# Optimization experiments

Hardware: AMD Instinct MI355X
Metric: run time of the kernel (lower is better)

## Reference

```python
import math
import jax, jax.numpy as jnp
from jax import lax

D_MODEL = 2048
BATCH = 4
SEQ = 4096
DEPTH = 2

GRID_W = 64
CTX_LEN = 256
ATTN_WIDTH = D_MODEL // 2
DA_HEAD_DIM = 128
DA_HEADS = ATTN_WIDTH // (2 * DA_HEAD_DIM)
SSM_WIDTH = D_MODEL // 4
SSM_GROUP = 16
SSM_GROUPS = SSM_WIDTH // SSM_GROUP
SSM_STATE = 64
FOURIER_WIDTH = D_MODEL - ATTN_WIDTH - SSM_WIDTH
FOURIER_HEADS = 4
FOURIER_GROUP = FOURIER_WIDTH // FOURIER_HEADS
MIX_WIDTH = ATTN_WIDTH + SSM_WIDTH + FOURIER_WIDTH
IN_WIDTH = 3 * ATTN_WIDTH + SSM_WIDTH + FOURIER_WIDTH
D_FF = -(-8 * D_MODEL // (3 * 256)) * 256
N_MOD = 6
Q_BLOCK = 128
ROPE_BASE = 10000.0
ROPE_PAIRS = DA_HEAD_DIM // 4
NORM_EPS = 1e-6
SUBLN_EPS = 1e-5
DT_MIN = 1e-3
DT_MAX = 1e-1
C_SCALE = 0.5


def rmsnorm(x, g, eps=NORM_EPS):
    xf = x.astype(jnp.float32)
    y = xf * lax.rsqrt(jnp.mean(xf * xf, axis=-1, keepdims=True) + eps)
    return (y * g.astype(jnp.float32)).astype(x.dtype)


def rope_tables(n_tokens):
    rows = n_tokens // GRID_W
    r = jnp.broadcast_to(jnp.arange(rows, dtype=jnp.float32)[:, None], (rows, GRID_W)).reshape(-1)
    col = jnp.broadcast_to(jnp.arange(GRID_W, dtype=jnp.float32)[None, :], (rows, GRID_W)).reshape(-1)
    inv = ROPE_BASE ** (-jnp.arange(ROPE_PAIRS, dtype=jnp.float32) / ROPE_PAIRS)
    ang = jnp.stack([r[:, None] * inv, col[:, None] * inv], axis=1)
    return jnp.cos(ang), jnp.sin(ang)


def apply_rope2d(x, cos, sin):
    b, t, h, m, d = x.shape
    xf = x.astype(jnp.float32).reshape(b, t, h, m, 2, 2, ROPE_PAIRS)
    x1, x2 = xf[..., 0, :], xf[..., 1, :]
    cs = cos[None, :, None, None]
    sn = sin[None, :, None, None]
    out = jnp.stack([x1 * cs - x2 * sn, x2 * cs + x1 * sn], axis=-2)
    return out.reshape(b, t, h, m, d).astype(x.dtype)


def diff_attend(q, k, v, lam):
    s = jnp.einsum('bqhcd,bkhcd->bhcqk', q, k).astype(jnp.float32) * (DA_HEAD_DIM ** -0.5)
    p = jax.nn.softmax(s, axis=-1)
    a = p[:, :, 0] - lam * p[:, :, 1]
    return jnp.einsum('bhqk,bkhe->bqhe', a.astype(v.dtype), v)


def diff_attention(q, k, v, qc, kc, vc, lam_q1, lam_k1, lam_q2, lam_k2, g_subln, lam_init, cos, sin, need_ctx):
    f32 = jnp.float32
    b, t = q.shape[:2]
    lam = (jnp.exp(jnp.sum(lam_q1.astype(f32) * lam_k1.astype(f32)))
           - jnp.exp(jnp.sum(lam_q2.astype(f32) * lam_k2.astype(f32))) + lam_init)
    q = apply_rope2d(q, cos, sin)
    k = apply_rope2d(k, cos, sin)
    k_all = jnp.concatenate([kc, k], axis=1)
    v_all = jnp.concatenate([vc, v], axis=1)
    nq = t // Q_BLOCK
    qb = q.reshape(b, nq, Q_BLOCK, DA_HEADS, 2, DA_HEAD_DIM).swapaxes(0, 1)
    o = lax.map(lambda blk: diff_attend(blk, k_all, v_all, lam), qb)
    o = o.swapaxes(0, 1).reshape(b, t, DA_HEADS, 2 * DA_HEAD_DIM)

    def finish(o_):
        return (rmsnorm(o_, g_subln, SUBLN_EPS) * (1.0 - lam_init)).reshape(o_.shape[0], o_.shape[1], ATTN_WIDTH)

    out = finish(o)
    out_c = finish(diff_attend(qc, kc, vc, lam)) if need_ctx else None
    return out, out_c


def _scan_combine(left, right):
    a1, b1 = left
    a2, b2 = right
    return a1 * a2, a2 * b1 + b2


def linear_recurrence(a_bar, bu, reverse):
    a_full = jnp.broadcast_to(a_bar, bu.shape)
    return lax.associative_scan(_scan_combine, (a_full, bu), reverse=reverse, axis=1)[1]


def s5_bidirectional(u, uc, a_re, a_im, log_dt, b_re, b_im, c_re, c_im, d_skip, w_glu, b_glu, need_ctx):
    f32 = jnp.float32
    bsz, t = u.shape[:2]
    ug = u.astype(f32).reshape(bsz, t, SSM_GROUPS, SSM_GROUP)
    ucg = uc.astype(f32).reshape(bsz, uc.shape[1], SSM_GROUPS, SSM_GROUP)
    dsk = d_skip.astype(f32).reshape(SSM_GROUPS, SSM_GROUP)
    y = dsk * ug
    yc = dsk * ucg if need_ctx else None
    u_cplx = ug.astype(jnp.complex64)
    uc_cplx = ucg.astype(jnp.complex64)
    for direction in range(2):
        rev = direction == 1
        lam_a = lax.complex(a_re[direction].astype(f32), a_im[direction].astype(f32))
        dt = jnp.exp(log_dt[direction].astype(f32))[:, None]
        a_bar = jnp.exp(lam_a * dt)
        b_bar = ((a_bar - 1.0) / lam_a)[:, :, None] * lax.complex(b_re[direction].astype(f32), b_im[direction].astype(f32))
        c_mat = lax.complex(c_re[direction].astype(f32), c_im[direction].astype(f32))
        h_ctx = linear_recurrence(a_bar, jnp.einsum('btgh,gph->btgp', uc_cplx, b_bar), rev)
        h0 = h_ctx[:, 0] if rev else h_ctx[:, -1]
        bu = jnp.einsum('btgh,gph->btgp', u_cplx, b_bar)
        edge = -1 if rev else 0
        bu = bu.at[:, edge].add(a_bar * h0)
        h = linear_recurrence(a_bar, bu, rev)
        y = y + jnp.real(jnp.einsum('btgp,ghp->btgh', h, c_mat))
        if need_ctx:
            yc = yc + jnp.real(jnp.einsum('btgp,ghp->btgh', h_ctx, c_mat))

    def glu(yy):
        g = jax.nn.gelu(yy.reshape(yy.shape[0], yy.shape[1], SSM_WIDTH))
        return g * jax.nn.sigmoid(g @ w_glu.astype(f32) + b_glu.astype(f32))

    out = glu(y).astype(u.dtype)
    out_c = glu(yc).astype(uc.dtype) if need_ctx else None
    return out, out_c


def fourier_mix(u, w_four, b_four):
    bsz, t = u.shape[:2]
    ug = u.astype(jnp.float32).reshape(bsz, t, FOURIER_HEADS, FOURIER_GROUP)
    mixed = jnp.real(jnp.fft.fft2(ug, axes=(1, 3), norm='ortho')).astype(u.dtype)
    out = jnp.einsum('btgc,gcd->btgd', mixed, w_four) + b_four
    return out.reshape(bsz, t, FOURIER_WIDTH)


def split_in(z):
    b, t = z.shape[:2]
    q = z[..., :ATTN_WIDTH].reshape(b, t, DA_HEADS, 2, DA_HEAD_DIM)
    k = z[..., ATTN_WIDTH:2 * ATTN_WIDTH].reshape(b, t, DA_HEADS, 2, DA_HEAD_DIM)
    v = z[..., 2 * ATTN_WIDTH:3 * ATTN_WIDTH].reshape(b, t, DA_HEADS, 2 * DA_HEAD_DIM)
    u_ssm = z[..., 3 * ATTN_WIDTH:3 * ATTN_WIDTH + SSM_WIDTH]
    u_four = z[..., 3 * ATTN_WIDTH + SSM_WIDTH:]
    return q, k, v, u_ssm, u_four


def swiglu(h, w_gate, w_up, w_down):
    return (jax.nn.silu(h @ w_gate) * (h @ w_up)) @ w_down


def setup_inputs(seed: int = 0) -> dict:
    key = jax.random.key(seed)
    ks = jax.random.split(key, 32)
    f32 = jnp.float32
    L, D, G, P, H = DEPTH, D_MODEL, SSM_GROUPS, SSM_STATE, SSM_GROUP

    def nrm(k, shape, scale):
        return jax.random.normal(k, shape, f32) * scale

    n_idx = jnp.arange(P, dtype=f32)
    return {
        'x': nrm(ks[0], (BATCH, SEQ, D), 1.0),
        'c': nrm(ks[1], (BATCH, D), 1.0),
        'ctx': nrm(ks[2], (BATCH, CTX_LEN, D), 1.0),
        'c_ctx': nrm(ks[3], (D,), 1.0),
        'w_mod': nrm(ks[4], (L, D, N_MOD * D), D ** -0.5),
        'b_mod': nrm(ks[5], (L, N_MOD * D), 0.01),
        'g_mix_pre': 1.0 + nrm(ks[6], (L, D), 0.02),
        'g_mix_post': 1.0 + nrm(ks[7], (L, D), 0.02),
        'g_ffn_pre': 1.0 + nrm(ks[8], (L, D), 0.02),
        'g_ffn_post': 1.0 + nrm(ks[9], (L, D), 0.02),
        'w_in': nrm(ks[10], (L, D, IN_WIDTH), D ** -0.5),
        'w_out': nrm(ks[11], (L, MIX_WIDTH, D), MIX_WIDTH ** -0.5),
        'lam_q1': nrm(ks[12], (L, DA_HEAD_DIM), 0.1),
        'lam_k1': nrm(ks[13], (L, DA_HEAD_DIM), 0.1),
        'lam_q2': nrm(ks[14], (L, DA_HEAD_DIM), 0.1),
        'lam_k2': nrm(ks[15], (L, DA_HEAD_DIM), 0.1),
        'g_subln': 1.0 + nrm(ks[16], (L, 2 * DA_HEAD_DIM), 0.02),
        'ssm_a_re': -0.5 + nrm(ks[17], (L, 2, G, P), 0.01),
        'ssm_a_im': math.pi * n_idx + nrm(ks[18], (L, 2, G, P), 0.01),
        'ssm_log_dt': jax.random.uniform(ks[19], (L, 2, G), f32, minval=math.log(DT_MIN), maxval=math.log(DT_MAX)),
        'ssm_b_re': nrm(ks[20], (L, 2, G, P, H), (2 * H) ** -0.5),
        'ssm_b_im': nrm(ks[21], (L, 2, G, P, H), (2 * H) ** -0.5),
        'ssm_c_re': nrm(ks[22], (L, 2, G, H, P), C_SCALE),
        'ssm_c_im': nrm(ks[23], (L, 2, G, H, P), C_SCALE),
        'ssm_d': nrm(ks[24], (L, SSM_WIDTH), 1.0),
        'w_glu': nrm(ks[25], (L, SSM_WIDTH, SSM_WIDTH), SSM_WIDTH ** -0.5),
        'b_glu': nrm(ks[26], (L, SSM_WIDTH), 0.01),
        'w_four': nrm(ks[27], (L, FOURIER_HEADS, FOURIER_GROUP, FOURIER_GROUP), FOURIER_GROUP ** -0.5),
        'b_four': nrm(ks[28], (L, FOURIER_HEADS, FOURIER_GROUP), 0.01),
        'w_gate': nrm(ks[29], (L, D, D_FF), D ** -0.5),
        'w_up': nrm(ks[30], (L, D, D_FF), D ** -0.5),
        'w_down': nrm(ks[31], (L, D_FF, D), D_FF ** -0.5),
    }


def reference(x, c, ctx, c_ctx, w_mod, b_mod, g_mix_pre, g_mix_post, g_ffn_pre, g_ffn_post, w_in, w_out,
              lam_q1, lam_k1, lam_q2, lam_k2, g_subln, ssm_a_re, ssm_a_im, ssm_log_dt, ssm_b_re, ssm_b_im,
              ssm_c_re, ssm_c_im, ssm_d, w_glu, b_glu, w_four, b_four, w_gate, w_up, w_down):
    n_tok = x.shape[1]
    cos, sin = rope_tables(n_tok)
    xl, xc = x, ctx
    for l in range(DEPTH):
        need_ctx = l < DEPTH - 1
        lam_init = 0.8 - 0.6 * math.exp(-0.3 * l)
        m = (jax.nn.silu(c) @ w_mod[l] + b_mod[l]).reshape(c.shape[0], 1, N_MOD, D_MODEL)
        mc = (jax.nn.silu(c_ctx) @ w_mod[l] + b_mod[l]).reshape(1, 1, N_MOD, D_MODEL)

        h = rmsnorm(xl, g_mix_pre[l]) * (1.0 + m[:, :, 1]) + m[:, :, 0]
        hc = rmsnorm(xc, g_mix_pre[l]) * (1.0 + mc[:, :, 1]) + mc[:, :, 0]
        q, k, v, u_ssm, u_four = split_in(h @ w_in[l])
        qc, kc, vc, uc_ssm, uc_four = split_in(hc @ w_in[l])
        att, att_c = diff_attention(q, k, v, qc, kc, vc, lam_q1[l], lam_k1[l], lam_q2[l], lam_k2[l],
                                    g_subln[l], lam_init, cos, sin, need_ctx)
        ssm, ssm_c = s5_bidirectional(u_ssm, uc_ssm, ssm_a_re[l], ssm_a_im[l], ssm_log_dt[l], ssm_b_re[l],
                                      ssm_b_im[l], ssm_c_re[l], ssm_c_im[l], ssm_d[l], w_glu[l], b_glu[l], need_ctx)
        four = fourier_mix(u_four, w_four[l], b_four[l])
        mix = jnp.concatenate([att, ssm, four], axis=-1) @ w_out[l]
        xl = xl + m[:, :, 2] * rmsnorm(mix, g_mix_post[l])

        f = swiglu(rmsnorm(xl, g_ffn_pre[l]) * (1.0 + m[:, :, 4]) + m[:, :, 3], w_gate[l], w_up[l], w_down[l])
        xl = xl + m[:, :, 5] * rmsnorm(f, g_ffn_post[l])

        if need_ctx:
            four_c = fourier_mix(uc_four, w_four[l], b_four[l])
            mix_c = jnp.concatenate([att_c, ssm_c, four_c], axis=-1) @ w_out[l]
            xc = xc + mc[:, :, 2] * rmsnorm(mix_c, g_mix_post[l])
            fc = swiglu(rmsnorm(xc, g_ffn_pre[l]) * (1.0 + mc[:, :, 4]) + mc[:, :, 3], w_gate[l], w_up[l], w_down[l])
            xc = xc + mc[:, :, 5] * rmsnorm(fc, g_ffn_post[l])
    return xl
```

## Files before the change

### kernel.hip

```cpp
#include <hip/hip_runtime.h>
#include <hip/hip_cooperative_groups.h>
#include <cstdio>
#include <cstdint>
namespace cg = cooperative_groups;

typedef unsigned short bf16_t;
using bf16x8 = __attribute__((ext_vector_type(8))) short;
using s16x4  = __attribute__((ext_vector_type(4))) short;
using f32x4  = __attribute__((ext_vector_type(4))) float;
using f32x16 = __attribute__((ext_vector_type(16))) float;
using u32x4  = __attribute__((ext_vector_type(4))) unsigned;
using u32x2  = __attribute__((ext_vector_type(2))) unsigned;
#define LAS __attribute__((address_space(3)))

constexpr int NB = 4, SEQ = 4096, CTXL = 256, TPB = SEQ + CTXL  , TT = NB * TPB  ;
constexpr int DM = 2048, NIN = 4608, DFF = 5632, NMODC = 6 * DM  ;
constexpr int NTHREADS = 512, SHM_BYTES = 131072;

constexpr size_t al256(size_t x) { return (x + 255) / 256 * 256; }
constexpr size_t OFF_X    = 0;
constexpr size_t OFF_WIN  = OFF_X + (size_t)TT * DM * 4;
constexpr size_t OFF_WOUT = OFF_WIN + (size_t)NIN * DM * 2;
constexpr size_t OFF_WGU  = OFF_WOUT + (size_t)DM * DM * 2;
constexpr size_t OFF_WD   = OFF_WGU + (size_t)2 * DFF * DM * 2;
// ... 243 lines not shown
    *(bf16x8*)(K_lds + (b) * SHM_K + KSWZ(sr, kc)) = S##_ks0; *(bf16x8*)(K_lds + (b) * SHM_K + KSWZ(32 + sr, kc)) = S##_ks1; } while (0)
#define SWAIT() asm volatile("s_waitcnt vmcnt(4)" ::: "memory")
#define RESC(a) do { if (__any((a) < 1.f)) { if (hi == 0) al_l[r32] = (a); asm volatile("s_waitcnt lgkmcnt(0)" ::: "memory"); \
    for (int d = 0; d < 4; ++d) for (int r = 0; r < 16; ++r) o[d][r] *= al_l[crow(r, hi)]; } } while (0)
  f32x16 pA0, pA1, pB0, pB1; float mnA, mnB, alA, alB; bf16x8 pa0, pa1, pa2, pa3; const int NT = seq / KVBLK;
  SLOAD(sA, 0); asm volatile("s_waitcnt vmcnt(0)" ::: "memory"); SWRITE(0, sA); __syncthreads();
  qkt(pA0, pA1, K_lds, qr, r32, hi); partialSM(pA0, pA1, m_reg, mnA, alA);
  SLOAD(sB, KVBLK); if (2 < NT) SLOAD(sA, 2 * KVBLK);
  SWAIT(); SWRITE(1, sB); __syncthreads();
  for (int j = 1; j + 1 < NT; j += 2) {
    SBAR(); qkt(pB0, pB1, K_lds + SHM_K, qr, r32, hi);
    finishSM(pA0, pA1, alA, l_reg, pa0, pa1, pa2, pa3); SBAR();
    SLOAD(sB, (j + 2) * KVBLK); SBAR();
    pv_d0(o, vb0, pa0, pa1, pa2, pa3); partialSM(pB0, pB1, m_reg, mnB, alB);
    __syncthreads(); SWAIT(); SWRITE(0, sA);
    RESC(alB); __syncthreads();
    SBAR(); qkt(pA0, pA1, K_lds, qr, r32, hi);
    finishSM(pB0, pB1, alB, l_reg, pa0, pa1, pa2, pa3); SBAR();
    if (j + 3 < NT) SLOAD(sA, (j + 3) * KVBLK); SBAR();
    pv_d0(o, vb0 + (int)SHM_V, pa0, pa1, pa2, pa3); partialSM(pA0, pA1, m_reg, mnA, alA);
    __syncthreads(); SWAIT(); SWRITE(1, sB);
    RESC(alA); __syncthreads();
  }
  SBAR(); qkt(pB0, pB1, K_lds + SHM_K, qr, r32, hi);
  finishSM(pA0, pA1, alA, l_reg, pa0, pa1, pa2, pa3); SBAR();
  pv_d0(o, vb0, pa0, pa1, pa2, pa3); partialSM(pB0, pB1, m_reg, mnB, alB);
  __syncthreads(); RESC(alB);
  finishSM(pB0, pB1, alB, l_reg, pa0, pa1, pa2, pa3); SBAR();
  pv_d0(o, vb0 + (int)SHM_V, pa0, pa1, pa2, pa3);
  if (hi == 0) li_l[r32] = l_reg; asm volatile("s_waitcnt lgkmcnt(0)" ::: "memory");
  float rli[16];
#pragma unroll
  for (int r = 0; r < 16; ++r) rli[r] = __builtin_amdgcn_rcpf(li_l[crow(r, hi)]);
  bf16_t* Ow = Ob + (long)(wid * QBLK) * LDO;
#pragma unroll
  for (int r = 0; r < 16; ++r) { int orow = crow(r, hi);
#pragma unroll
    for (int d0 = 0; d0 < 4; ++d0) Ow[(long)orow * LDO + d0 * 32 + r32] = (bf16_t)(cvtpk(o[d0][r] * rli[r], 0.f) & 0xffff); }
#undef SLOAD
#undef SWRITE
#undef SWAIT
#undef RESC
  __syncthreads();
}
}

struct Ctx {
  int tid, wid, lane, blk, nblk, gwave, nwave; long gtid, nthr;
};

__device__ __forceinline__ const float* modp(const Params& p, int l, int v, int j) { return (const float*)(p.ws + OFF_MOD) + ((size_t)(l * 5 + v) * NMODC + (size_t)j * DM); }

__device__ __forceinline__ void convert_weights(const Params& p, const Ctx& c, int l, float* lds) {
  constexpr int T0 = 56 * 32, T1 = 32 * 32, T2 = 176 * 32, T3 = 32 * 88, T4 = 8 * 8, TALL = T0 + T1 + T2 + T3 + T4;
  for (int it = c.blk; it < TALL; it += c.nblk) {
    int mat, ti = it;
    if (ti < T0) mat = 0; else if ((ti -= T0) < T1) mat = 1; else if ((ti -= T1) < T2) mat = 2; else if ((ti -= T2) < T3) mat = 3; else { ti -= T3; mat = 4; }
    const float* src; long ld; bf16_t* dst; long dld; int nkt;
    if (mat == 0) { src = p.w_in + (size_t)l * DM * 4096; ld = 4096; dst = (bf16_t*)(p.ws + OFF_WIN); dld = DM; nkt = 32; }
    else if (mat == 1) { src = p.w_out + (size_t)l * DM * DM; ld = DM; dst = (bf16_t*)(p.ws + OFF_WOUT); dld = DM; nkt = 32; }
    else if (mat == 2) { src = p.w_gate + (size_t)l * DM * DFF; ld = DFF; dst = (bf16_t*)(p.ws + OFF_WGU); dld = DM; nkt = 32; }
    else if (mat == 3) { src = p.w_down + (size_t)l * DFF * DM; ld = DM; dst = (bf16_t*)(p.ws + OFF_WD); dld = DFF; nkt = 88; }
    else { src = p.w_glu + (size_t)l * 512 * 512; ld = 512; dst = (bf16_t*)(p.ws + OFF_WGLU); dld = 512; nkt = 8; }
    const int n0 = (ti / nkt) * 64, k0 = (ti % nkt) * 64;
    {
      const int nn = c.tid & 63, np = n0 + nn; int scol = np;
      if (mat == 0) { if (np < 2048) scol = (np & ~0x30) | ((np & 16) << 1) | ((np & 32) >> 1); }
      else if (mat == 2) { const int pn = np >> 8, bj = (np >> 7) & 1; scol = pn * 128 + (np & 127); if (bj) src = p.w_up + (size_t)l * DM * DFF; }
#pragma unroll
      for (int i = 0; i < 8; ++i) { const int kk = (c.tid >> 6) + 8 * i; lds[kk * 65 + nn] = src[(size_t)(k0 + kk) * ld + scol]; }
    }
    __syncthreads();
    {
      const int nn = c.tid >> 3, kc = (c.tid & 7) * 8;
      float v[8];
#pragma unroll
      for (int i = 0; i < 8; ++i) v[i] = lds[(kc + i) * 65 + nn];
      u32x4 w = {cvtpk(v[0], v[1]), cvtpk(v[2], v[3]), cvtpk(v[4], v[5]), cvtpk(v[6], v[7])};
      *(u32x4*)(dst + (size_t)(n0 + nn) * dld + k0 + kc) = w;
    }
    __syncthreads();
  }
}

__device__ __forceinline__ void fold_four(const Params& p, const Ctx& c, int l, float* lds) {
  float* WlT = lds;
  float* Wc = lds + 128 * 68;
  const float* wcs = (const float*)(p.ws + OFF_WCS) + (size_t)l * 2 * 4 * 128 * 128;
  bf16_t* dstb = (bf16_t*)(p.ws + OFF_WIN);
  for (int u = c.blk; u < 256; u += c.nblk) {
    const int kt = u & 31, cs = (u >> 5) & 1, g = u >> 6, k0 = kt * 64;
    const float* src = p.w_in + (size_t)l * DM * 4096 + 3584 + g * 128;
    for (int i = c.tid; i < 64 * 128; i += NTHREADS) { const int kk = i >> 7, cc = i & 127; WlT[cc * 68 + kk] = src[(size_t)(k0 + kk) * 4096 + cc]; }
    const float* wsrc = wcs + (size_t)(cs * 4 + g) * 128 * 128;
    for (int i = c.tid; i < 128 * 128; i += NTHREADS) Wc[i] = wsrc[i];
    __syncthreads();
    const int kq = c.tid & 15, dq = c.tid >> 4;
    f32x4 acc[4] = {};
    for (int cc = 0; cc < 128; ++cc) {
      const f32x4 a = *(const f32x4*)(WlT + cc * 68 + kq * 4), w = *(const f32x4*)(Wc + cc * 128 + dq * 4);
#pragma unroll
      for (int di = 0; di < 4; ++di) acc[di] += a * w[di];
    }
#pragma unroll
    for (int di = 0; di < 4; ++di) { u32x2 o = {cvtpk(acc[di][0], acc[di][1]), cvtpk(acc[di][2], acc[di][3])};
      *(u32x2*)(dstb + (size_t)(3584 + cs * 512 + g * 128 + dq * 4 + di) * DM + k0 + kq * 4) = o; }
    __syncthreads();
  }
}


__device__ __forceinline__ void ssm_tables(const Params& p, const Ctx& c) {
  float2* PW = (float2*)(p.ws + OFF_PW); float2* BB = (float2*)(p.ws + OFF_BB);
  for (long i = c.gtid; i < 2L * 32 * 2 * 64; i += c.nthr) { const int pp = (int)(i & 63), idx = (int)(i >> 6);
    const int d = idx & 1, g = (idx >> 1) & 31, l = idx >> 6, iidx = (l * 2 + d) * 32 + g;
    const float lre = p.ssm_a_re[iidx * 64 + pp], lim = p.ssm_a_im[iidx * 64 + pp], dt = expf(p.ssm_log_dt[iidx]);
    float ar = 1.f, ai = 0.f;
    for (int j = 0; j <= 32; ++j) { const float mag = expf(lre * dt * (float)j); float sn, cs; my_sincos(lim * dt * (float)j, sn, cs);
      PW[((size_t)idx * 33 + j) * 64 + pp] = make_float2(mag * cs, mag * sn); if (j == 1) { ar = mag * cs; ai = mag * sn; } }
    const float nr = ar - 1.f, ni = ai, den = 1.f / (lre * lre + lim * lim), cr = (nr * lre + ni * lim) * den, ci = (ni * lre - nr * lim) * den;
    const float* br = p.ssm_b_re + ((size_t)iidx * 64 + pp) * 16; const float* bi = p.ssm_b_im + ((size_t)iidx * 64 + pp) * 16;
    for (int h = 0; h < 16; ++h) BB[((size_t)idx * 64 + pp) * 16 + h] = make_float2(cr * br[h] - ci * bi[h], cr * bi[h] + ci * br[h]); }
}
__device__ __forceinline__ void ssm_build_mef(const Params& p, const Ctx& c, int l) {
  const float2* PW = (const float2*)(p.ws + OFF_PW) + (size_t)l * 32 * 2 * 33 * 64; const float2* BB = (const float2*)(p.ws + OFF_BB) + (size_t)l * 32 * 2 * 64 * 16;
  float* MK = (float*)(p.ws + OFF_MK) + (size_t)l * 32 * 2 * 32 * 256; bf16_t* EM = (bf16_t*)(p.ws + OFF_EM); bf16_t* TF = (bf16_t*)(p.ws + OFF_TF);
  for (long i = c.gtid; i < 32L * 2 * 32 * 256; i += c.nthr) { const int hp = (int)(i & 15), h = (int)((i >> 4) & 15), j = (int)((i >> 8) & 31), gd = (int)(i >> 13), d = gd & 1, g = gd >> 1;
    const size_t ci = ((size_t)((l * 2 + d) * 32 + g) * 16 + h) * 64; const float2* pw = PW + ((size_t)gd * 33 + j) * 64; const float2* bb = BB + (size_t)gd * 64 * 16 + hp; float a = 0.f;
    for (int pp = 0; pp < 64; ++pp) { const float cr = p.ssm_c_re[ci + pp], cim = p.ssm_c_im[ci + pp]; const float2 b = bb[pp * 16], w = pw[pp];
      const float wr = cr * b.x - cim * b.y, wi = cr * b.y + cim * b.x; a += wr * w.x - wi * w.y; }
    MK[i] = a; }
  for (long i = c.gtid; i < 32L * 256 * 32 * 2; i += c.nthr) { const int hh = (int)(i & 1), s = (int)((i >> 1) & 31), n = (int)((i >> 6) & 255), g = (int)(i >> 14), ri = n & 1, pp = (n >> 1) & 63, d = n >> 7;
// ... 1 lines not shown
#pragma unroll
    for (int k = 0; k < 8; ++k) { const float2 b = bb[k]; v[k] = ri ? (w.x * b.y + w.y * b.x) : (w.x * b.x - w.y * b.y); }
    u32x4 o = {cvtpk(v[0], v[1]), cvtpk(v[2], v[3]), cvtpk(v[4], v[5]), cvtpk(v[6], v[7])}; *(u32x4*)(EM + ((size_t)g * 256 + n) * 512 + s * 16 + hh * 8) = o; }
  for (long i = c.gtid; i < 32L * 512 * 2 * 16; i += c.nthr) { const int pq = (int)(i & 15), d = (int)((i >> 4) & 1), n = (int)((i >> 5) & 511), g = (int)(i >> 14), h = n & 15, t = n >> 4;
    const int gd = g * 2 + d, f = d ? 32 - t : t + 1; const size_t ci = ((size_t)((l * 2 + d) * 32 + g) * 16 + h) * 64 + pq * 4; const float2* pw = PW + ((size_t)gd * 33 + f) * 64 + pq * 4; float v[8];
#pragma unroll
    for (int k = 0; k < 4; ++k) { const float cr = p.ssm_c_re[ci + k], cim = p.ssm_c_im[ci + k]; const float2 w = pw[k]; v[2 * k] = cr * w.x - cim * w.y; v[2 * k + 1] = -(cr * w.y + cim * w.x); }
    u32x4 o = {cvtpk(v[0], v[1]), cvtpk(v[2], v[3]), cvtpk(v[4], v[5]), cvtpk(v[6], v[7])}; *(u32x4*)(TF + ((size_t)g * 512 + n) * 768 + 512 + d * 128 + pq * 8) = o; }
}
__device__ __forceinline__ void ssm_build_t(const Params& p, const Ctx& c, int l) {
  const float* MK = (const float*)(p.ws + OFF_MK) + (size_t)l * 32 * 2 * 32 * 256; bf16_t* TF = (bf16_t*)(p.ws + OFF_TF);
  for (long i = c.gtid; i < 32L * 512 * 32 * 2; i += c.nthr) { const int hh = (int)(i & 1), s = (int)((i >> 1) & 31), n = (int)((i >> 6) & 511), g = (int)(i >> 15), h = n & 15, t = n >> 4;
    const int lag = t - s; float v[8];
    if (lag != 0) { const float* m = MK + ((size_t)((g * 2 + (lag < 0 ? 1 : 0)) * 32 + (lag < 0 ? -lag : lag)) * 16 + h) * 16 + hh * 8;
#pragma unroll
      for (int k = 0; k < 8; ++k) v[k] = m[k]; }
    else { const float* m0 = MK + ((size_t)((g * 2) * 32) * 16 + h) * 16 + hh * 8; const float* m1 = MK + ((size_t)((g * 2 + 1) * 32) * 16 + h) * 16 + hh * 8; const float dsk = p.ssm_d[(size_t)l * 512 + g * 16 + h];
#pragma unroll
      for (int k = 0; k < 8; ++k) v[k] = m0[k] + m1[k] + ((hh * 8 + k) == h ? dsk : 0.f); }
    u32x4 o = {cvtpk(v[0], v[1]), cvtpk(v[2], v[3]), cvtpk(v[4], v[5]), cvtpk(v[6], v[7])}; *(u32x4*)(TF + ((size_t)g * 512 + n) * 768 + s * 16 + hh * 8) = o; }
}
__device__ __forceinline__ void ssm_carry(const Params& p, const Ctx& c, int l) {
  if (c.wid != 0) return;
  const float2* PW = (const float2*)(p.ws + OFF_PW) + (size_t)l * 32 * 2 * 33 * 64; const float* SB = (const float*)(p.ws + OFF_Z2 + Z2_SB); bf16_t* UG = (bf16_t*)(p.ws + OFF_Z2 + Z2_UG);
  for (int i = c.blk * 64 + c.lane; i < NB * 32 * 2 * 64; i += c.nblk * 64) { const int pp = i & 63, d = (i >> 6) & 1, g = (i >> 7) & 31, b = i >> 12;
    const float2 a32 = PW[((size_t)(g * 2 + d) * 33 + 32) * 64 + pp]; float hr = 0.f, hi = 0.f;
    const size_t rbase = (size_t)g * 768 + b * 136; const int col = (d * 64 + pp) * 2;
#pragma unroll 8
    for (int k = 0; k < 136; ++k) { const int ch = d == 0 ? k : (k < 8 ? 7 - k : 143 - k);
      const float2 s = *(const float2*)(SB + (rbase + ch) * 256 + col);
      *(unsigned*)(UG + (rbase + ch) * 768 + 512 + col) = cvtpk(hr, hi);
      const float nr = a32.x * hr - a32.y * hi + s.x, ni = a32.x * hi + a32.y * hr + s.y; hr = nr; hi = ni; } }
}

__device__ __forceinline__ void phase0a(const Params& p, const Ctx& c, float* lds) {
  for (int i = c.tid; i < 5 * DM; i += NTHREADS) { const float v = i < 4 * DM ? p.c[i] : p.c_ctx[i - 4 * DM]; lds[i] = v * sigmoidf_(v); }
  __syncthreads();
  {
    float* MP = (float*)(p.ws + OFF_MP);
    for (long it = c.gtid; it < 16 * 6144; it += c.nthr) {
      const int cq = (int)(it % 6144), ks = (int)(it / 6144); const int gc = cq * 4, l = gc / NMODC, col = gc % NMODC;
      const float* wp = p.w_mod + ((size_t)l * DM + (size_t)ks * 128) * NMODC + col;
      f32x4 a[5] = {};
#pragma unroll 8
      for (int k = 0; k < 128; ++k) { const f32x4 w = *(const f32x4*)(wp + (size_t)k * NMODC);
#pragma unroll
        for (int v = 0; v < 5; ++v) a[v] += w * lds[v * DM + ks * 128 + k]; }
#pragma unroll
      for (int v = 0; v < 5; ++v) *(f32x4*)(MP + ((size_t)ks * 5 + v) * 24576 + gc) = a[v];
    }
  }
  __syncthreads();
  {
    f32x4* X = (f32x4*)(p.ws + OFF_X);
    for (long i = c.gtid; i < (long)TT * 512; i += c.nthr) { const int r = (int)(i >> 9), c4 = (int)(i & 511), b = r / TPB, t = r % TPB;
      const f32x4* src = t < CTXL ? (const f32x4*)(p.ctx + ((size_t)b * CTXL + t) * DM) : (const f32x4*)(p.x + ((size_t)b * SEQ + (t - CTXL)) * DM);
      X[i] = src[c4]; }
  }
  {
    float* rc = (float*)(p.ws + OFF_ROPE); float* rs = rc + 64 * 32;
    for (long i = c.gtid; i < 64 * 32; i += c.nthr) { const int pos = (int)(i >> 5), pp = (int)(i & 31);
      const float inv = (float)exp2(-(double)pp / 32.0 * 13.287712379549449); float s, cc; my_sincos((float)pos * inv, s, cc); rc[i] = cc; rs[i] = s; }
  }
  {
    bf16_t* DL = (bf16_t*)(p.ws + OFF_DFTL);
    for (long i = c.gtid; i < 2L * 4096 * 512; i += c.nthr) { const int part = (int)(i >> 21), k = (int)((i >> 9) & 4095), t0 = (int)(i & 511) * 8; float v[8];
#pragma unroll
      for (int j = 0; j < 8; ++j) { const float ph = (float)((k * (t0 + j)) & 4095) * (1.f / 4096.f); v[j] = (part ? __builtin_amdgcn_sinf(ph) : __builtin_amdgcn_cosf(ph)) * (1.f / 64.f); }
      u32x4 w = {cvtpk(v[0], v[1]), cvtpk(v[2], v[3]), cvtpk(v[4], v[5]), cvtpk(v[6], v[7])}; *(u32x4*)(DL + i * 8) = w; }
    bf16_t* DC = (bf16_t*)(p.ws + OFF_DFTC);
    for (long i = c.gtid; i < 2L * 256 * 32; i += c.nthr) { const int part = (int)(i >> 13), k = (int)((i >> 5) & 255), t0 = (int)(i & 31) * 8; float v[8];
#pragma unroll
      for (int j = 0; j < 8; ++j) { const float ph = (float)((k * (t0 + j)) & 255) * (1.f / 256.f); v[j] = (part ? __builtin_amdgcn_sinf(ph) : __builtin_amdgcn_cosf(ph)) * (1.f / 16.f); }
      u32x4 w = {cvtpk(v[0], v[1]), cvtpk(v[2], v[3]), cvtpk(v[4], v[5]), cvtpk(v[6], v[7])}; *(u32x4*)(DC + i * 8) = w; }
  }
  {
    float* W = (float*)(p.ws + OFF_WCS);
    for (long i = c.gtid; i < 2L * 2 * 4 * 128 * 128; i += c.nthr) { const int d = (int)(i & 127), cc = (int)((i >> 7) & 127), g = (int)((i >> 14) & 3), cs = (int)((i >> 16) & 1), l = (int)(i >> 17);
      const float* wf = p.w_four + ((size_t)(l * 4 + g) * 128) * 128 + d; float a = 0.f;
      for (int j = 0; j < 128; ++j) { const float ph = (float)((j * cc) & 127) * (1.f / 128.f); a += (cs ? __builtin_amdgcn_sinf(ph) : __builtin_amdgcn_cosf(ph)) * wf[(size_t)j * 128]; }
      W[i] = a * 0.08838834764831845f; }
  }
}

__device__ __forceinline__ void reduce_mod(const Params& p, const Ctx& c) {
  const float* MP = (const float*)(p.ws + OFF_MP); float* MOD = (float*)(p.ws + OFF_MOD);
  for (long o = c.gtid; o < 5L * 24576; o += c.nthr) { const int v = (int)(o / 24576), gc = (int)(o % 24576), l = gc / NMODC, col = gc % NMODC;
    float a = p.b_mod[gc];
#pragma unroll
    for (int ks = 0; ks < 16; ++ks) a += MP[((size_t)ks * 5 + v) * 24576 + gc];
    MOD[(size_t)(l * 5 + v) * NMODC + col] = a; }
}

__device__ __forceinline__ void prenorm_row(const f32x4 (&x)[8], float rinv, const float* g, const float* sc, const float* sh, bf16_t* dst, int lane) {
#pragma unroll
  for (int i = 0; i < 8; ++i) { const int col = (lane + 64 * i) * 4; const f32x4 gg = *(const f32x4*)(g + col), s1 = *(const f32x4*)(sc + col), s0 = *(const f32x4*)(sh + col);
    const f32x4 y = (x[i] * rinv * gg) * (s1 + 1.f) + s0; u32x2 o = {cvtpk(y[0], y[1]), cvtpk(y[2], y[3])}; *(u32x2*)(dst + col) = o; }
}
__device__ __forceinline__ float sumsq8(const f32x4 (&x)[8]) { float s = 0.f;
#pragma unroll
  for (int i = 0; i < 8; ++i) s += x[i][0] * x[i][0] + x[i][1] * x[i][1] + x[i][2] * x[i][2] + x[i][3] * x[i][3];
  return wave_sum(s); }

__device__ __forceinline__ void phase_prenorm(const Params& p, const Ctx& c, int l) {
  const float* X = (const float*)(p.ws + OFF_X); bf16_t* Hn = (bf16_t*)(p.ws + OFF_HN);
  for (int row = c.gwave; row < TT; row += c.nwave) { const int b = row / TPB, t = row % TPB, v = t < CTXL ? 4 : b;
    f32x4 x[8]; const f32x4* xr = (const f32x4*)(X + (size_t)row * DM);
#pragma unroll
    for (int i = 0; i < 8; ++i) x[i] = xr[c.lane + 64 * i];
    const float rinv = rsqrtf(sumsq8(x) * (1.f / DM) + 1e-6f);
    prenorm_row(x, rinv, p.g_mix_pre + (size_t)l * DM, modp(p, l, v, 1), modp(p, l, v, 0), Hn + (size_t)row * DM, c.lane); }
}
__device__ __forceinline__ void phase_postmix(const Params& p, const Ctx& c, int l, bool last) {
  float* X = (float*)(p.ws + OFF_X); const float* MIX = (const float*)(p.ws + OFF_Z1); bf16_t* Hn = (bf16_t*)(p.ws + OFF_HN);
  for (int row = c.gwave; row < TT; row += c.nwave) { const int b = row / TPB, t = row % TPB, v = t < CTXL ? 4 : b; if (last && t < CTXL) continue;
    f32x4 m[8], x[8]; const f32x4* mr = (const f32x4*)(MIX + (size_t)row * DM); f32x4* xr = (f32x4*)(X + (size_t)row * DM);
#pragma unroll
    for (int i = 0; i < 8; ++i) { m[i] = mr[c.lane + 64 * i]; x[i] = xr[c.lane + 64 * i]; }
    const float r1 = rsqrtf(sumsq8(m) * (1.f / DM) + 1e-6f); const float* gp = p.g_mix_post + (size_t)l * DM; const float* m2 = modp(p, l, v, 2);
#pragma unroll
    for (int i = 0; i < 8; ++i) { const int col = (c.lane + 64 * i) * 4; x[i] += *(const f32x4*)(m2 + col) * (m[i] * r1 * *(const f32x4*)(gp + col)); xr[c.lane + 64 * i] = x[i]; }
    const float r2 = rsqrtf(sumsq8(x) * (1.f / DM) + 1e-6f);
    prenorm_row(x, r2, p.g_ffn_pre + (size_t)l * DM, modp(p, l, v, 4), modp(p, l, v, 3), Hn + (size_t)row * DM, c.lane); }
}
__device__ __forceinline__ void phase_postffn(const Params& p, const Ctx& c, int l, bool last) {
  float* X = (float*)(p.ws + OFF_X); const float* F = (const float*)(p.ws + OFF_Z1); bf16_t* Hn = (bf16_t*)(p.ws + OFF_HN);
  for (int row = c.gwave; row < TT; row += c.nwave) { const int b = row / TPB, t = row % TPB, v = t < CTXL ? 4 : b; if (last && t < CTXL) continue;
    f32x4 m[8], x[8]; const f32x4* mr = (const f32x4*)(F + (size_t)row * DM); f32x4* xr = (f32x4*)(X + (size_t)row * DM);
#pragma unroll
    for (int i = 0; i < 8; ++i) { m[i] = mr[c.lane + 64 * i]; x[i] = xr[c.lane + 64 * i]; }
    const float r1 = rsqrtf(sumsq8(m) * (1.f / DM) + 1e-6f); const float* gp = p.g_ffn_post + (size_t)l * DM; const float* m5 = modp(p, l, v, 5);
#pragma unroll
    for (int i = 0; i < 8; ++i) { const int col = (c.lane + 64 * i) * 4; x[i] += *(const f32x4*)(m5 + col) * (m[i] * r1 * *(const f32x4*)(gp + col)); }
    if (last) { f32x4* o = (f32x4*)(p.out + ((size_t)b * SEQ + (t - CTXL)) * DM);
#pragma unroll
      for (int i = 0; i < 8; ++i) o[c.lane + 64 * i] = x[i]; }
    else {
#pragma unroll
      for (int i = 0; i < 8; ++i) xr[c.lane + 64 * i] = x[i];
      const float r2 = rsqrtf(sumsq8(x) * (1.f / DM) + 1e-6f);
      prenorm_row(x, r2, p.g_mix_pre + (size_t)(l + 1) * DM, modp(p, l + 1, v, 1), modp(p, l + 1, v, 0), Hn + (size_t)row * DM, c.lane); } }
}

typedef f32x4 Acc[2][2][4][2];
__device__ __forceinline__ int lat_pm(int i) { return (i >> 4) * 17 + 1 + (i & 15); }

struct SchedMN {
  const char* A; const char* B; size_t strA, strB;
  int nM, nN, pn0, latonly, nextra, blk, nblk;
  __device__ __forceinline__ bool next(int i, gm::Unit& u) const {
    const int it = i * nblk + blk, nmain = nM * nN;
    if (it < nmain) { gm::tile_of(it, nM, nN, u.pm, u.pn); if (latonly) u.pm = lat_pm(u.pm); u.pn += pn0; return true; }
    if (it < nmain + nextra) { const int j = it - nmain; u.pm = (j / 10) * 17; u.pn = 4 + (j % 10); return true; }
    return false;
  }
  __device__ __forceinline__ const char* pA(const gm::Unit& u) const { return A + (size_t)u.pm * strA; }
  __device__ __forceinline__ const char* pB(const gm::Unit& u) const { return B + (size_t)u.pn * strB; }
};

struct EpiIn {
  bf16_t *Qb, *Kb, *Vb, *UG; const float *rc, *rs;
  __device__ __forceinline__ void operator()(const Acc& acc, const gm::Unit& u, int wr, int wc, int fr, int fq) const {
    const int pm = u.pm, pn = u.pn; const bool isctx = (pm % 17) == 0; const int brow = pm * 256;
#pragma unroll
    for (int ai = 0; ai < 2; ++ai)
#pragma unroll
      for (int m = 0; m < 4; ++m) { const int row = brow + ai * 128 + wr * 64 + m * 16 + fr;
        if (pn < 8) { bf16_t* dst = Qb + (size_t)(pn >> 2) * TT * 1024 + (size_t)row * 1024 + (pn & 3) * 256 + wc * 32 + fq * 4;
          f32x4 cs = {1.f, 1.f, 1.f, 1.f}, sn = {0.f, 0.f, 0.f, 0.f};
          if (!isctx) { const int tl = (row % TPB) - CTXL; const int pos = (wc >> 1) ? (tl & 63) : (tl >> 6); const int p0 = (wc & 1) * 16 + fq * 4;
            cs = *(const f32x4*)(rc + pos * 32 + p0); sn = *(const f32x4*)(rs + pos * 32 + p0); }
#pragma unroll
          for (int bj = 0; bj < 2; ++bj) { const f32x4 v1 = acc[ai][bj][m][0], v2 = acc[ai][bj][m][1]; const f32x4 o1 = v1 * cs - v2 * sn, o2 = v2 * cs + v1 * sn;
            u32x2 w1 = {cvtpk(o1[0], o1[1]), cvtpk(o1[2], o1[3])}, w2 = {cvtpk(o2[0], o2[1]), cvtpk(o2[2], o2[3])};
            *(u32x2*)(dst + bj * 128) = w1; *(u32x2*)(dst + bj * 128 + 16) = w2; } }
        else if (pn < 12) { bf16_t* dst = Vb + (size_t)row * 1024 + (pn - 8) * 256 + wc * 32 + fq * 4;
#pragma unroll
          for (int bj = 0; bj < 2; ++bj)
#pragma unroll
            for (int n = 0; n < 2; ++n) { const f32x4 v = acc[ai][bj][m][n]; u32x2 w = {cvtpk(v[0], v[1]), cvtpk(v[2], v[3])}; *(u32x2*)(dst + bj * 128 + n * 16) = w; } }
        else { const int b = row / TPB, t = row % TPB; bf16_t* dst = UG + ((size_t)(b * 136 + (t >> 5))) * 768 + (t & 31) * 16 + ((fq * 4) & 15);
#pragma unroll
          for (int bj = 0; bj < 2; ++bj)
// ... 78 lines not shown
          for (int n = 0; n < 2; ++n) *(f32x4*)(dr + bj * 128 + n * 16) = acc[ai][bj][m][n]; }
  } };
__device__ __forceinline__ void phase_ssm_states(const Params& p, const Ctx& c, LAS unsigned char* lds) {
  const SchedSsmS S{p.ws + OFF_Z2 + Z2_UG, p.ws + OFF_EM, c.blk, c.nblk}; const EpiSsmS E{(float*)(p.ws + OFF_Z2 + Z2_SB)};
  gm::gemm_phase<true>(lds, 768, 512, 512, S, E);
}
struct SchedSsmY { const char *UG, *TF; int blk, nblk;
  __device__ __forceinline__ bool next(int i, gm::Unit& u) const { const int it = i * nblk + blk; if (it >= 192) return false; u.pm = it >> 1; u.pn = it & 1; return true; }
  __device__ __forceinline__ const char* pA(const gm::Unit& u) const { const int g = u.pm / 3, pm = u.pm % 3; return UG + ((size_t)g * 768 + pm * 256) * 768 * 2; }
  __device__ __forceinline__ const char* pB(const gm::Unit& u) const { const int g = u.pm / 3; return TF + ((size_t)g * 512 + u.pn * 256) * 768 * 2; } };
struct EpiSsmY { bf16_t* Gg; int last;
  __device__ __forceinline__ void operator()(const Acc& acc, const gm::Unit& u, int wr, int wc, int fr, int fq) const { const int g = u.pm / 3, pm = u.pm % 3;
#pragma unroll
    for (int ai = 0; ai < 2; ++ai)
#pragma unroll
      for (int m = 0; m < 4; ++m) { const int r = pm * 256 + ai * 128 + wr * 64 + m * 16 + fr; if (r >= 544) continue; const int b = r / 136, ch = r % 136; if (last && ch < 8) continue;
        bf16_t* dr = Gg + ((size_t)b * TPB + ch * 32) * 512 + g * 16 + ((fq * 4) & 15);
#pragma unroll
        for (int bj = 0; bj < 2; ++bj)
#pragma unroll
          for (int n = 0; n < 2; ++n) { const int t = (u.pn * 256 + bj * 128 + wc * 32 + n * 16 + fq * 4) >> 4; const f32x4 y = acc[ai][bj][m][n];
            u32x2 w = {cvtpk(gelu_tanh(y[0]), gelu_tanh(y[1])), cvtpk(gelu_tanh(y[2]), gelu_tanh(y[3]))}; *(u32x2*)(dr + (size_t)t * 512) = w; } }
  } };
__device__ __forceinline__ void phase_ssm_y(const Params& p, const Ctx& c, bool last, LAS unsigned char* lds) {
  const SchedSsmY S{p.ws + OFF_Z2 + Z2_UG, p.ws + OFF_TF, c.blk, c.nblk}; const EpiSsmY E{(bf16_t*)(p.ws + OFF_Z2 + Z2_GG), last ? 1 : 0};
  gm::gemm_phase<true>(lds, 768, 768, 768, S, E);
}

struct EpiGlu {
  const bf16_t* Gg; bf16_t* Cat; const float* bg;
  __device__ __forceinline__ void operator()(const Acc& acc, const gm::Unit& u, int wr, int wc, int fr, int fq) const { const int pm = u.pm, pn = u.pn;
#pragma unroll
    for (int ai = 0; ai < 2; ++ai)
#pragma unroll
      for (int m = 0; m < 4; ++m) { const int row = pm * 256 + ai * 128 + wr * 64 + m * 16 + fr;
#pragma unroll
        for (int bj = 0; bj < 2; ++bj)
#pragma unroll
          for (int n = 0; n < 2; ++n) { const int col = pn * 256 + bj * 128 + wc * 32 + n * 16 + fq * 4; const f32x4 z = acc[ai][bj][m][n] + *(const f32x4*)(bg + col);
            const u32x2 gw = *(const u32x2*)(Gg + (size_t)row * 512 + col);
            const float g0 = __uint_as_float(gw[0] << 16), g1 = __uint_as_float(gw[0] & 0xffff0000u), g2 = __uint_as_float(gw[1] << 16), g3 = __uint_as_float(gw[1] & 0xffff0000u);
            u32x2 w = {cvtpk(g0 * sigmoidf_(z[0]), g1 * sigmoidf_(z[1])), cvtpk(g2 * sigmoidf_(z[2]), g3 * sigmoidf_(z[3]))};
            *(u32x2*)(Cat + (size_t)row * DM + 1024 + col) = w; } }
  }
};
__device__ __forceinline__ void phase_glu(const Params& p, const Ctx& c, int l, bool last, LAS unsigned char* lds) {
  SchedMN S; S.A = p.ws + OFF_Z2 + Z2_GG; S.B = p.ws + OFF_WGLU; S.strA = (size_t)256 * 512 * 2; S.strB = (size_t)256 * 512 * 2; S.blk = c.blk; S.nblk = c.nblk;
  S.nM = last ? 64 : 68; S.latonly = last ? 1 : 0; S.nN = 2; S.pn0 = 0; S.nextra = 0;
  EpiGlu E; E.Gg = (const bf16_t*)(p.ws + OFF_Z2 + Z2_GG); E.Cat = (bf16_t*)(p.ws + OFF_Z2 + Z2_CAT); E.bg = p.b_glu + (size_t)l * 512;
  gm::gemm_phase<true>(lds, 512, 512, 512, S, E);
}

struct EpiF32 {
  float* O;
  __device__ __forceinline__ void operator()(const Acc& acc, const gm::Unit& u, int wr, int wc, int fr, int fq) const {
    float* dst = O + (size_t)u.pm * 256 * DM + u.pn * 256 + wc * 32 + fq * 4;
#pragma unroll
    for (int ai = 0; ai < 2; ++ai)
#pragma unroll
      for (int m = 0; m < 4; ++m) { float* dr = dst + (size_t)(ai * 128 + wr * 64 + m * 16 + fr) * DM;
#pragma unroll
        for (int bj = 0; bj < 2; ++bj)
#pragma unroll
          for (int n = 0; n < 2; ++n) *(f32x4*)(dr + bj * 128 + n * 16) = acc[ai][bj][m][n]; }
  }
};
template <int KK>
__device__ __forceinline__ void phase_gemm_f32out(const Params& p, const Ctx& c, bool last, const char* A, const char* W, LAS unsigned char* lds) {
  SchedMN S; S.A = A; S.B = W; S.strA = (size_t)256 * KK * 2; S.strB = (size_t)256 * KK * 2; S.blk = c.blk; S.nblk = c.nblk;
  S.nM = last ? 64 : 68; S.latonly = last ? 1 : 0; S.nN = 8; S.pn0 = 0; S.nextra = 0;
  EpiF32 E; E.O = (float*)(p.ws + OFF_Z1);
  gm::gemm_phase<true>(lds, KK, KK, KK, S, E);
}

struct EpiGU {
  bf16_t* ACT;
  __device__ __forceinline__ void operator()(const Acc& acc, const gm::Unit& u, int wr, int wc, int fr, int fq) const {
    bf16_t* dst = ACT + (size_t)u.pm * 256 * DFF + u.pn * 128 + wc * 32 + fq * 4;
#pragma unroll
    for (int ai = 0; ai < 2; ++ai)
#pragma unroll
      for (int m = 0; m < 4; ++m) { bf16_t* dr = dst + (size_t)(ai * 128 + wr * 64 + m * 16 + fr) * DFF;
#pragma unroll
        for (int n = 0; n < 2; ++n) { const f32x4 g = acc[ai][0][m][n], uu = acc[ai][1][m][n];
          u32x2 w = {cvtpk(g[0] * sigmoidf_(g[0]) * uu[0], g[1] * sigmoidf_(g[1]) * uu[1]), cvtpk(g[2] * sigmoidf_(g[2]) * uu[2], g[3] * sigmoidf_(g[3]) * uu[3])};
          *(u32x2*)(dr + n * 16) = w; } }
  }
};
__device__ __forceinline__ void phase_gemm_gu(const Params& p, const Ctx& c, bool last, LAS unsigned char* lds) {
  SchedMN S; S.A = p.ws + OFF_HN; S.B = p.ws + OFF_WGU; S.strA = (size_t)256 * DM * 2; S.strB = (size_t)256 * DM * 2; S.blk = c.blk; S.nblk = c.nblk;
  S.nM = last ? 64 : 68; S.latonly = last ? 1 : 0; S.nN = 44; S.pn0 = 0; S.nextra = 0;
  EpiGU E; E.ACT = (bf16_t*)(p.ws + OFF_Z2);
  gm::gemm_phase<true>(lds, DM, DM, DM, S, E);
}

__device__ __forceinline__ void phase_attn(const Params& p, const Ctx& c, int l, char* lds) {
  const bf16_t* Qb = (const bf16_t*)(p.ws + OFF_Z1 + Z1_Q); const bf16_t* Kb = (const bf16_t*)(p.ws + OFF_Z1 + Z1_K); const bf16_t* Vb = (const bf16_t*)(p.ws + OFF_Z1 + Z1_V);
  bf16_t* O = (bf16_t*)(p.ws + OFF_HN);
  const int ntot = (l == 0) ? 1024 + 64 : 1024;
  for (int v = c.blk; v < ntot; v += c.nblk) {
    int combo, qb, seq;
    if (v < 1024) { const int rd = v >> 8, w = v & 255; combo = rd * 16 + (w & 7) * 2 + ((w >> 3) >> 4); qb = 1 + ((w >> 3) & 15); seq = TPB; }
    else { combo = v - 1024; qb = 0; seq = CTXL; }
    const int e = combo & 1, mp = (combo >> 1) & 1, h = (combo >> 2) & 3, b = combo >> 4;
    const size_t r0 = (size_t)b * TPB;
    at::body(Qb + (r0 + qb * 256) * 1024 + (h * 2 + mp) * 128, Kb + r0 * 1024 + (h * 2 + mp) * 128, Vb + r0 * 1024 + h * 256 + e * 128,
             O + (r0 + qb * 256) * DM + (h * 2 + mp) * 256 + e * 128, seq, lds);
  }
}

__device__ __forceinline__ void phase_combine(const Params& p, const Ctx& c, int l, bool last) {
  const bf16_t* O = (const bf16_t*)(p.ws + OFF_HN); bf16_t* Cat = (bf16_t*)(p.ws + OFF_Z2 + Z2_CAT);
  const float* FC = (const float*)(p.ws + OFF_Z2 + Z2_FC); const float* FS = (const float*)(p.ws + OFF_Z2 + Z2_FS);
  const float lam_init = 0.8f - 0.6f * expf(-0.3f * (float)l);
  float lam;
  { const float a1 = p.lam_q1[l * 128 + c.lane] * p.lam_k1[l * 128 + c.lane] + p.lam_q1[l * 128 + 64 + c.lane] * p.lam_k1[l * 128 + 64 + c.lane];
    const float a2 = p.lam_q2[l * 128 + c.lane] * p.lam_k2[l * 128 + c.lane] + p.lam_q2[l * 128 + 64 + c.lane] * p.lam_k2[l * 128 + 64 + c.lane];
    lam = expf(wave_sum(a1)) - expf(wave_sum(a2)) + lam_init; }
  const f32x4 gs = *(const f32x4*)(p.g_subln + (size_t)l * 256 + c.lane * 4);
  for (int row = c.gwave; row < TT; row += c.nwave) { const int t = row % TPB; if (last && t < CTXL) continue;
    const bf16_t* orow = O + (size_t)row * DM; bf16_t* crow_ = Cat + (size_t)row * DM;
#pragma unroll
    for (int h = 0; h < 4; ++h) { const u32x2 a = *(const u32x2*)(orow + (h * 2) * 256 + c.lane * 4), bq = *(const u32x2*)(orow + (h * 2 + 1) * 256 + c.lane * 4);
      f32x4 o; o[0] = __uint_as_float(a[0] << 16) - lam * __uint_as_float(bq[0] << 16); o[1] = __uint_as_float(a[0] & 0xffff0000u) - lam * __uint_as_float(bq[0] & 0xffff0000u);
// ... 155 lines not shown
```

Before: 6.025 ms.

## Store GEMM outputs as bf16, drop input copy, widen weight-convert tiles

The output-projection and down-projection GEMM epilogues now write bf16 instead of fp32 into the Z1 scratch, and the post-mix and post-FFN phases unpack bf16 when reading it. This halves that intermediate traffic, at the cost of rounding the sub-layer outputs to bf16 before the RMSNorm. The upfront copy of ctx and x into the fp32 residual buffer is removed: layer 0 reads directly from the inputs through a row-source helper. The weight conversion also uses 256-column tiles with a 32-element register batch per thread, giving fewer, larger iterations.

Result: faster. 5.864 ms (-2.7%).

```diff
diff --git a/kernel.hip b/kernel.hip
--- a/kernel.hip
+++ b/kernel.hip
@@ -319,7 +319,7 @@
 __device__ __forceinline__ const float* modp(const Params& p, int l, int v, int j) { return (const float*)(p.ws + OFF_MOD) + ((size_t)(l * 5 + v) * NMODC + (size_t)j * DM); }
 
 __device__ __forceinline__ void convert_weights(const Params& p, const Ctx& c, int l, float* lds) {
-  constexpr int T0 = 56 * 32, T1 = 32 * 32, T2 = 176 * 32, T3 = 32 * 88, T4 = 8 * 8, TALL = T0 + T1 + T2 + T3 + T4;
+  constexpr int T0 = 14 * 32, T1 = 8 * 32, T2 = 44 * 32, T3 = 8 * 88, T4 = 2 * 8, TALL = T0 + T1 + T2 + T3 + T4;
   for (int it = c.blk; it < TALL; it += c.nblk) {
     int mat, ti = it;
     if (ti < T0) mat = 0; else if ((ti -= T0) < T1) mat = 1; else if ((ti -= T1) < T2) mat = 2; else if ((ti -= T2) < T3) mat = 3; else { ti -= T3; mat = 4; }
@@ -329,22 +329,26 @@
     else if (mat == 2) { src = p.w_gate + (size_t)l * DM * DFF; ld = DFF; dst = (bf16_t*)(p.ws + OFF_WGU); dld = DM; nkt = 32; }
     else if (mat == 3) { src = p.w_down + (size_t)l * DFF * DM; ld = DM; dst = (bf16_t*)(p.ws + OFF_WD); dld = DFF; nkt = 88; }
     else { src = p.w_glu + (size_t)l * 512 * 512; ld = 512; dst = (bf16_t*)(p.ws + OFF_WGLU); dld = 512; nkt = 8; }
-    const int n0 = (ti / nkt) * 64, k0 = (ti % nkt) * 64;
+    const int n0 = (ti / nkt) * 256, k0 = (ti % nkt) * 64;
     {
-      const int nn = c.tid & 63, np = n0 + nn; int scol = np;
+      const int nn = c.tid & 255, kk0 = c.tid >> 8, np = n0 + nn; int scol = np;
       if (mat == 0) { if (np < 2048) scol = (np & ~0x30) | ((np & 16) << 1) | ((np & 32) >> 1); }
       else if (mat == 2) { const int pn = np >> 8, bj = (np >> 7) & 1; scol = pn * 128 + (np & 127); if (bj) src = p.w_up + (size_t)l * DM * DFF; }
-#pragma unroll
-      for (int i = 0; i < 8; ++i) { const int kk = (c.tid >> 6) + 8 * i; lds[kk * 65 + nn] = src[(size_t)(k0 + kk) * ld + scol]; }
+      const float* sp = src + (size_t)(k0 + kk0) * ld + scol; float v[32];
+#pragma unroll
+      for (int i = 0; i < 32; ++i) v[i] = sp[(size_t)(2 * i) * ld];
+#pragma unroll
+      for (int i = 0; i < 32; ++i) lds[(kk0 + 2 * i) * 257 + nn] = v[i];
     }
     __syncthreads();
     {
-      const int nn = c.tid >> 3, kc = (c.tid & 7) * 8;
-      float v[8];
-#pragma unroll
-      for (int i = 0; i < 8; ++i) v[i] = lds[(kc + i) * 65 + nn];
-      u32x4 w = {cvtpk(v[0], v[1]), cvtpk(v[2], v[3]), cvtpk(v[4], v[5]), cvtpk(v[6], v[7])};
-      *(u32x4*)(dst + (size_t)(n0 + nn) * dld + k0 + kc) = w;
+      const int kc = (c.tid & 7) * 8;
+#pragma unroll
+      for (int j = 0; j < 4; ++j) { const int nn = (c.tid >> 3) + 64 * j; float v[8];
+#pragma unroll
+        for (int i = 0; i < 8; ++i) v[i] = lds[(kc + i) * 257 + nn];
+        u32x4 w = {cvtpk(v[0], v[1]), cvtpk(v[2], v[3]), cvtpk(v[4], v[5]), cvtpk(v[6], v[7])};
+        *(u32x4*)(dst + (size_t)(n0 + nn) * dld + k0 + kc) = w; }
     }
     __syncthreads();
   }
@@ -452,12 +456,6 @@
   }
   __syncthreads();
   {
-    f32x4* X = (f32x4*)(p.ws + OFF_X);
-    for (long i = c.gtid; i < (long)TT * 512; i += c.nthr) { const int r = (int)(i >> 9), c4 = (int)(i & 511), b = r / TPB, t = r % TPB;
-      const f32x4* src = t < CTXL ? (const f32x4*)(p.ctx + ((size_t)b * CTXL + t) * DM) : (const f32x4*)(p.x + ((size_t)b * SEQ + (t - CTXL)) * DM);
-      X[i] = src[c4]; }
-  }
-  {
     float* rc = (float*)(p.ws + OFF_ROPE); float* rs = rc + 64 * 32;
     for (long i = c.gtid; i < 64 * 32; i += c.nthr) { const int pos = (int)(i >> 5), pp = (int)(i & 31);
       const float inv = (float)exp2(-(double)pp / 32.0 * 13.287712379549449); float s, cc; my_sincos((float)pos * inv, s, cc); rc[i] = cc; rs[i] = s; }
@@ -502,21 +500,25 @@
   for (int i = 0; i < 8; ++i) s += x[i][0] * x[i][0] + x[i][1] * x[i][1] + x[i][2] * x[i][2] + x[i][3] * x[i][3];
   return wave_sum(s); }
 
+__device__ __forceinline__ const float* xrow_src(const Params& p, int l, int b, int t, int row) {
+  if (l != 0) return (const float*)(p.ws + OFF_X) + (size_t)row * DM;
+  const float* base = t < CTXL ? p.ctx : p.x; const size_t off = t < CTXL ? ((size_t)b * CTXL + t) * DM : ((size_t)b * SEQ + (t - CTXL)) * DM; return base + off;
+}
 __device__ __forceinline__ void phase_prenorm(const Params& p, const Ctx& c, int l) {
-  const float* X = (const float*)(p.ws + OFF_X); bf16_t* Hn = (bf16_t*)(p.ws + OFF_HN);
+  bf16_t* Hn = (bf16_t*)(p.ws + OFF_HN);
   for (int row = c.gwave; row < TT; row += c.nwave) { const int b = row / TPB, t = row % TPB, v = t < CTXL ? 4 : b;
-    f32x4 x[8]; const f32x4* xr = (const f32x4*)(X + (size_t)row * DM);
+    f32x4 x[8]; const f32x4* xr = (const f32x4*)xrow_src(p, l, b, t, row);
 #pragma unroll
     for (int i = 0; i < 8; ++i) x[i] = xr[c.lane + 64 * i];
     const float rinv = rsqrtf(sumsq8(x) * (1.f / DM) + 1e-6f);
     prenorm_row(x, rinv, p.g_mix_pre + (size_t)l * DM, modp(p, l, v, 1), modp(p, l, v, 0), Hn + (size_t)row * DM, c.lane); }
 }
 __device__ __forceinline__ void phase_postmix(const Params& p, const Ctx& c, int l, bool last) {
-  float* X = (float*)(p.ws + OFF_X); const float* MIX = (const float*)(p.ws + OFF_Z1); bf16_t* Hn = (bf16_t*)(p.ws + OFF_HN);
+  float* X = (float*)(p.ws + OFF_X); const bf16_t* MIX = (const bf16_t*)(p.ws + OFF_Z1); bf16_t* Hn = (bf16_t*)(p.ws + OFF_HN);
   for (int row = c.gwave; row < TT; row += c.nwave) { const int b = row / TPB, t = row % TPB, v = t < CTXL ? 4 : b; if (last && t < CTXL) continue;
-    f32x4 m[8], x[8]; const f32x4* mr = (const f32x4*)(MIX + (size_t)row * DM); f32x4* xr = (f32x4*)(X + (size_t)row * DM);
-#pragma unroll
-    for (int i = 0; i < 8; ++i) { m[i] = mr[c.lane + 64 * i]; x[i] = xr[c.lane + 64 * i]; }
+    f32x4 m[8], x[8]; const u32x2* mr = (const u32x2*)(MIX + (size_t)row * DM); f32x4* xr = (f32x4*)(X + (size_t)row * DM); const f32x4* xs = (const f32x4*)xrow_src(p, l, b, t, row);
+#pragma unroll
+    for (int i = 0; i < 8; ++i) { const u32x2 w = mr[c.lane + 64 * i]; m[i] = (f32x4){__uint_as_float(w[0] << 16), __uint_as_float(w[0] & 0xffff0000u), __uint_as_float(w[1] << 16), __uint_as_float(w[1] & 0xffff0000u)}; x[i] = xs[c.lane + 64 * i]; }
     const float r1 = rsqrtf(sumsq8(m) * (1.f / DM) + 1e-6f); const float* gp = p.g_mix_post + (size_t)l * DM; const float* m2 = modp(p, l, v, 2);
 #pragma unroll
     for (int i = 0; i < 8; ++i) { const int col = (c.lane + 64 * i) * 4; x[i] += *(const f32x4*)(m2 + col) * (m[i] * r1 * *(const f32x4*)(gp + col)); xr[c.lane + 64 * i] = x[i]; }
@@ -524,11 +526,11 @@
     prenorm_row(x, r2, p.g_ffn_pre + (size_t)l * DM, modp(p, l, v, 4), modp(p, l, v, 3), Hn + (size_t)row * DM, c.lane); }
 }
 __device__ __forceinline__ void phase_postffn(const Params& p, const Ctx& c, int l, bool last) {
-  float* X = (float*)(p.ws + OFF_X); const float* F = (const float*)(p.ws + OFF_Z1); bf16_t* Hn = (bf16_t*)(p.ws + OFF_HN);
+  float* X = (float*)(p.ws + OFF_X); const bf16_t* F = (const bf16_t*)(p.ws + OFF_Z1); bf16_t* Hn = (bf16_t*)(p.ws + OFF_HN);
   for (int row = c.gwave; row < TT; row += c.nwave) { const int b = row / TPB, t = row % TPB, v = t < CTXL ? 4 : b; if (last && t < CTXL) continue;
-    f32x4 m[8], x[8]; const f32x4* mr = (const f32x4*)(F + (size_t)row * DM); f32x4* xr = (f32x4*)(X + (size_t)row * DM);
-#pragma unroll
-    for (int i = 0; i < 8; ++i) { m[i] = mr[c.lane + 64 * i]; x[i] = xr[c.lane + 64 * i]; }
+    f32x4 m[8], x[8]; const u32x2* mr = (const u32x2*)(F + (size_t)row * DM); f32x4* xr = (f32x4*)(X + (size_t)row * DM);
+#pragma unroll
+    for (int i = 0; i < 8; ++i) { const u32x2 w = mr[c.lane + 64 * i]; m[i] = (f32x4){__uint_as_float(w[0] << 16), __uint_as_float(w[0] & 0xffff0000u), __uint_as_float(w[1] << 16), __uint_as_float(w[1] & 0xffff0000u)}; x[i] = xr[c.lane + 64 * i]; }
     const float r1 = rsqrtf(sumsq8(m) * (1.f / DM) + 1e-6f); const float* gp = p.g_ffn_post + (size_t)l * DM; const float* m5 = modp(p, l, v, 5);
 #pragma unroll
     for (int i = 0; i < 8; ++i) { const int col = (c.lane + 64 * i) * 4; x[i] += *(const f32x4*)(m5 + col) * (m[i] * r1 * *(const f32x4*)(gp + col)); }
@@ -713,24 +715,24 @@
 }
 
 struct EpiF32 {
-  float* O;
+  bf16_t* O;
   __device__ __forceinline__ void operator()(const Acc& acc, const gm::Unit& u, int wr, int wc, int fr, int fq) const {
-    float* dst = O + (size_t)u.pm * 256 * DM + u.pn * 256 + wc * 32 + fq * 4;
+    bf16_t* dst = O + (size_t)u.pm * 256 * DM + u.pn * 256 + wc * 32 + fq * 4;
 #pragma unroll
     for (int ai = 0; ai < 2; ++ai)
 #pragma unroll
-      for (int m = 0; m < 4; ++m) { float* dr = dst + (size_t)(ai * 128 + wr * 64 + m * 16 + fr) * DM;
+      for (int m = 0; m < 4; ++m) { bf16_t* dr = dst + (size_t)(ai * 128 + wr * 64 + m * 16 + fr) * DM;
 #pragma unroll
         for (int bj = 0; bj < 2; ++bj)
 #pragma unroll
-          for (int n = 0; n < 2; ++n) *(f32x4*)(dr + bj * 128 + n * 16) = acc[ai][bj][m][n]; }
+          for (int n = 0; n < 2; ++n) { const f32x4 v = acc[ai][bj][m][n]; u32x2 w = {cvtpk(v[0], v[1]), cvtpk(v[2], v[3])}; *(u32x2*)(dr + bj * 128 + n * 16) = w; } }
   }
 };
 template <int KK>
 __device__ __forceinline__ void phase_gemm_f32out(const Params& p, const Ctx& c, bool last, const char* A, const char* W, LAS unsigned char* lds) {
   SchedMN S; S.A = A; S.B = W; S.strA = (size_t)256 * KK * 2; S.strB = (size_t)256 * KK * 2; S.blk = c.blk; S.nblk = c.nblk;
   S.nM = last ? 64 : 68; S.latonly = last ? 1 : 0; S.nN = 8; S.pn0 = 0; S.nextra = 0;
-  EpiF32 E; E.O = (float*)(p.ws + OFF_Z1);
+  EpiF32 E; E.O = (bf16_t*)(p.ws + OFF_Z1);
   gm::gemm_phase<true>(lds, KK, KK, KK, S, E);
 }
 
```
